# Kernel tuning notes

Hardware: AMD Instinct MI355X
Metric: run time of the kernel (lower is better)

Reference implementation:

```python
import math
import jax
import jax.numpy as jnp
from jax import lax

D_MODEL = 2048
BATCH = 2
SEQ = 4096
DEPTH = 4
DEC_BATCH = 32
DEC_SEQ = 4
PAST_LEN = 16384

N_BRANCH = 4
BRANCH_WIDTH = D_MODEL // 2
GLA_HEADS = 4
GLA_QK = BRANCH_WIDTH // 2
GLA_V = BRANCH_WIDTH
GLA_DK = GLA_QK // GLA_HEADS
GLA_DV = GLA_V // GLA_HEADS
GLA_GATE_RANK = 16
GLA_TAU = 16.0
GLA_CHUNK = 64
SWA_HEAD_DIM = 64
SWA_Q_HEADS = BRANCH_WIDTH // SWA_HEAD_DIM
SWA_KV_HEADS = 2
WINDOW = 128
SWA_BLOCK = 128
RWKV_HEAD = 64
RWKV_HEADS = BRANCH_WIDTH // RWKV_HEAD
RWKV_DECAY_RANK = 64
RWKV_A_RANK = 64
RWKV_GATE_RANK = 128
RWKV_SIZES = (BRANCH_WIDTH, BRANCH_WIDTH, BRANCH_WIDTH, RWKV_DECAY_RANK, RWKV_A_RANK, RWKV_GATE_RANK)
RWKV_COLS = 3 * BRANCH_WIDTH + RWKV_DECAY_RANK + RWKV_A_RANK + RWKV_GATE_RANK
MEM_TOKENS = 256
MEM_HEADS = 4
MEM_HEAD_DIM = BRANCH_WIDTH // MEM_HEADS
D_FF = -(-8 * D_MODEL // (3 * 256)) * 256
DEEPNORM_ALPHA = (2 * DEPTH) ** 0.25
DEEPNORM_BETA = (8 * DEPTH) ** -0.25
NEG = -1e30
IN_SIZES = (GLA_QK, GLA_QK, GLA_V, GLA_V, GLA_GATE_RANK,
            SWA_Q_HEADS * SWA_HEAD_DIM, SWA_KV_HEADS * SWA_HEAD_DIM, SWA_KV_HEADS * SWA_HEAD_DIM,
            RWKV_COLS, MEM_HEADS * MEM_HEAD_DIM, N_BRANCH * D_MODEL)


def _split(u, sizes):
    pts, acc = [], 0
    for s in sizes[:-1]:
        acc += s
        pts.append(acc)
    return jnp.split(u, pts, axis=-1)


def _heads(t, h):
    return t.reshape(t.shape[:-1] + (h, t.shape[-1] // h))


def layer_norm(x, g, b, eps=1e-5):
    xf = x.astype(jnp.float32)
    mu = xf.mean(-1, keepdims=True)
    var = jnp.mean(jnp.square(xf - mu), -1, keepdims=True)
    return ((xf - mu) * lax.rsqrt(var + eps) * g + b).astype(x.dtype)


def head_norm(o, g, b, eps):
    of = o.astype(jnp.float32)
    mu = of.mean(-1, keepdims=True)
    var = jnp.mean(jnp.square(of - mu), -1, keepdims=True)
    n = (of - mu) * lax.rsqrt(var + eps)
    return n.reshape(o.shape[:-2] + (-1,)) * g + b


def alibi_slopes():
    return 2.0 ** (-8.0 * jnp.arange(1, SWA_Q_HEADS + 1, dtype=jnp.float32) / SWA_Q_HEADS)


def sink_softmax(s, sink):
    m = jnp.maximum(s.max(-1, keepdims=True), sink)
    p = jnp.exp(s - m)
    return p / (p.sum(-1, keepdims=True) + jnp.exp(sink - m))


def gla_chunked(q, k, v, log_a, s0):
    B, L, H, _ = q.shape
    C = math.gcd(GLA_CHUNK, L)
    n = L // C

    def to_chunks(t):
        return t.reshape(B, n, C, H, t.shape[-1]).transpose(1, 0, 3, 2, 4)

    causal = jnp.tril(jnp.ones((C, C), dtype=bool))

    def step(S, inp):
        qi, ki, vi, ai = inp
        b = jnp.cumsum(ai, axis=-2)
        q_dec = qi * jnp.exp(b)
        att = jnp.einsum('bhtk,bhsk->bhts', q_dec, ki * jnp.exp(-b))
        att = jnp.where(causal, att, 0.0)
        o = jnp.einsum('bhts,bhsv->bhtv', att, vi) + jnp.einsum('bhtk,bhkv->bhtv', q_dec, S)
        b_last = b[:, :, -1:, :]
        S = (jnp.exp(b_last[:, :, 0, :])[..., None] * S
             + jnp.einsum('bhsk,bhsv->bhkv', ki * jnp.exp(b_last - b), vi))
        return S, o

    S, o = lax.scan(step, s0, (to_chunks(q), to_chunks(k), to_chunks(v), to_chunks(log_a)))
    return o.transpose(1, 0, 3, 2, 4).reshape(B, L, H, v.shape[-1]), S


def swa_banded(q, k, v, sinks):
    B, L, HQ, D = q.shape
    KV = k.shape[2]
    G = HQ // KV
    T = SWA_BLOCK
    nb = L // T
    qb = q.reshape(B, nb, T, KV, G, D)

    def with_prev(t):
        tb = t.reshape(B, nb, T, KV, D)
        prev = jnp.concatenate([jnp.zeros_like(tb[:, :1]), tb[:, :-1]], axis=1)
        return jnp.concatenate([prev, tb], axis=2)

    k2, v2 = with_prev(k), with_prev(v)
    s = jnp.einsum('bntkgd,bnskd->bnkgts', qb, k2).astype(jnp.float32) * SWA_HEAD_DIM ** -0.5
    dist = T + jnp.arange(T)[:, None] - jnp.arange(2 * T)[None, :]
    valid = (dist >= 0) & (dist <= WINDOW)
    valid = valid[None] & ((jnp.arange(nb) > 0)[:, None, None] | (jnp.arange(2 * T) >= T)[None, None, :])
    slopes = alibi_slopes().reshape(KV, G, 1, 1)
    s = jnp.where(valid[None, :, None, None], s - slopes * dist, NEG)
    p = sink_softmax(s, sinks.astype(jnp.float32).reshape(KV, G, 1, 1))
    o = jnp.einsum('bnkgts,bnskd->bntkgd', p.astype(v.dtype), v2)
    return o.reshape(B, L, HQ, D)


def swa_with_buffer(q, k, v, kbuf, vbuf, sinks):
    B, L, HQ, D = q.shape
    KV = k.shape[2]
    G = HQ // KV
    W = kbuf.shape[1]
    kc = jnp.concatenate([kbuf.astype(k.dtype), k], axis=1)
    vc = jnp.concatenate([vbuf.astype(v.dtype), v], axis=1)
    s = jnp.einsum('btkgd,bskd->bkgts', q.reshape(B, L, KV, G, D), kc).astype(jnp.float32) * SWA_HEAD_DIM ** -0.5
    dist = W + jnp.arange(L)[:, None] - jnp.arange(W + L)[None, :]
    valid = (dist >= 0) & (dist <= WINDOW)
    slopes = alibi_slopes().reshape(KV, G, 1, 1)
    s = jnp.where(valid, s - slopes * dist, NEG)
    p = sink_softmax(s, sinks.astype(jnp.float32).reshape(KV, G, 1, 1))
    o = jnp.einsum('bkgts,bskd->btkgd', p.astype(v.dtype), vc).reshape(B, L, HQ, D)
    return o, kc[:, L:], vc[:, L:]


def rwkv7_scan(r, w, k, v, kk, a, s0):
    def step(S, inp):
        rt, wt, kt, vt, kkt, at = inp
        S = (S * wt[:, :, None, :]
             - jnp.einsum('bhvk,bhk->bhv', S, kkt)[..., None] * (kkt * at)[:, :, None, :]
             + vt[..., None] * kt[:, :, None, :])
        return S, jnp.einsum('bhvk,bhk->bhv', S, rt)

    xs = tuple(t.transpose(1, 0, 2, 3) for t in (r, w, k, v, kk, a))
    S, y = lax.scan(step, s0, xs)
    return y.transpose(1, 0, 2, 3), S


def rwkv7_branch(ru, prev, s0, p):
    B, L, _ = ru.shape
    f32 = jnp.float32
    shifted = jnp.concatenate([prev.astype(ru.dtype), ru[:, :-1]], axis=1)
    xm = (ru + (shifted - ru) * p['rwkv_mu']).astype(f32)
    r, k, v, wd, ad, gd = _split(xm, RWKV_SIZES)
    log_w = -jax.nn.softplus(-(p['rwkv_w0'] + jnp.tanh(wd) @ p['rwkv_w2'])) - 0.5
    decay = jnp.exp(-jnp.exp(log_w))
    a = jax.nn.sigmoid(p['rwkv_a0'] + ad @ p['rwkv_a2'])
    g = jax.nn.sigmoid(gd) @ p['rwkv_g2']
    kk = _heads(k * p['rwkv_k_k'], RWKV_HEADS)
    kk = kk / jnp.maximum(jnp.sqrt(jnp.sum(kk * kk, axis=-1, keepdims=True)), 1e-12)
    k = k * (1.0 + (a - 1.0) * p['rwkv_k_a'])
    rh, kh, vh, ah, wh = (_heads(t, RWKV_HEADS) for t in (r, k, v, a, decay))
    y, S = rwkv7_scan(rh, wh, kh, vh, kk, ah, s0.astype(f32))
    y = head_norm(y, p['rwkv_ln_g'], p['rwkv_ln_b'], 64e-5)
    bonus = (jnp.sum(rh * kh * p['rwkv_r_k'], axis=-1, keepdims=True) * vh).reshape(B, L, BRANCH_WIDTH)
    out = (y + bonus) * g
    return out.astype(ru.dtype), S.astype(s0.dtype), ru[:, -1:]


def mem_attend(q, mk, mv):
    s = jnp.einsum('bthd,bmhd->bhtm', q, mk.astype(q.dtype)).astype(jnp.float32) * MEM_HEAD_DIM ** -0.5
    pr = jax.nn.softmax(s, axis=-1)
    return jnp.einsum('bhtm,bmhd->bthd', pr.astype(q.dtype), mv.astype(q.dtype))


def trunk_layer(h, p, mem_k, mem_v, gla_s0, rwkv_s0, rwkv_prev, swa_kbuf, swa_vbuf):
    B, L, _ = h.shape
    f32 = jnp.float32
    u = h @ p['w_in']
    gq, gk, gv, gr, ga, sq, sk, sv, ru, mq, gpre = _split(u, IN_SIZES)

    log_a = jax.nn.log_sigmoid((ga @ p['gla_a_up'] + p['gla_a_b']).astype(f32)) / GLA_TAU
    o_a, gla_s = gla_chunked(_heads(gq, GLA_HEADS).astype(f32) * GLA_DK ** -0.5,
                             _heads(gk, GLA_HEADS).astype(f32),
                             _heads(gv, GLA_HEADS).astype(f32),
                             _heads(log_a, GLA_HEADS), gla_s0.astype(f32))
    o_a = (head_norm(o_a, p['gla_norm_g'], p['gla_norm_b'], 1e-5) * jax.nn.silu(gr.astype(f32))).astype(h.dtype)

    q_b = _heads(sq, SWA_Q_HEADS)
    k_b = _heads(sk, SWA_KV_HEADS)
    v_b = _heads(sv, SWA_KV_HEADS)
    if swa_kbuf is None:
        o_b = swa_banded(q_b, k_b, v_b, p['swa_sinks'])
        new_kbuf, new_vbuf = k_b[:, L - WINDOW:], v_b[:, L - WINDOW:]
    else:
        o_b, new_kbuf, new_vbuf = swa_with_buffer(q_b, k_b, v_b, swa_kbuf, swa_vbuf, p['swa_sinks'])
    o_b = o_b.reshape(B, L, BRANCH_WIDTH).astype(h.dtype)

    o_c, rwkv_s, rwkv_last = rwkv7_branch(ru, rwkv_prev, rwkv_s0, p)

    o_m = mem_attend(_heads(mq, MEM_HEADS), mem_k, mem_v).reshape(B, L, BRANCH_WIDTH).astype(h.dtype)

    branches = jnp.stack([o_a, o_b, o_c.astype(h.dtype), o_m], axis=2)
    gate = jax.nn.sigmoid(gpre.reshape(B, L, N_BRANCH, D_MODEL) + p['gate_b'])
    merged = jnp.einsum('btnd,btnd->btd', gate, jnp.einsum('btnw,nwd->btnd', branches, p['w_branch']))
    x = layer_norm(DEEPNORM_ALPHA * h + merged @ p['w_out'], p['ln1_g'], p['ln1_b'])

    gg, uu = jnp.split(x @ p['w_gu'], 2, axis=-1)
    x = layer_norm(DEEPNORM_ALPHA * x + (jax.nn.silu(gg) * uu) @ p['w_down'], p['ln2_g'], p['ln2_b'])
    return x, new_kbuf, new_vbuf, gla_s, rwkv_s, rwkv_last


def setup_inputs(seed: int = 0) -> dict:
    key = jax.random.key(seed)
# ... rest of the reference not shown
```

## Files before the change

kernel.hip:

```cpp
#include <hip/hip_runtime.h>
#include <cstdio>
#include <cstdint>
#include <cstring>

#define LAS __attribute__((address_space(3)))
typedef unsigned short bf16_t;
typedef short bf16x8 __attribute__((ext_vector_type(8)));
typedef float f32x4 __attribute__((ext_vector_type(4)));
typedef float f32x2 __attribute__((ext_vector_type(2)));
typedef unsigned u32x4 __attribute__((ext_vector_type(4)));
typedef unsigned u32x2 __attribute__((ext_vector_type(2)));

constexpr int DM = 2048, NL = 4;
constexpr int PB = 2, PS = 4096, MP = PB * PS;
constexpr int SB = 32, SS = 4, MS = SB * SS;
constexpr int MT = MP + MS;
constexpr int MPAD = 8448;
constexpr int NIN = 16912, NINP = 17152;
constexpr int U_GQ = 0, U_GK = 512, U_GV = 1024, U_GR = 2048, U_GA = 3072, U_SQ = 3328, U_SK = 4352, U_SV = 4480, U_RU = 4608, U_MQ = 7936, U_GP = 8960;
constexpr int RWC = 3328, BW = 1024, DFF = 5632, MEMT = 256;
constexpr float ALPHA = 1.681792830507429f;

constexpr size_t O_YP = 0;
constexpr size_t O_YS = O_YP + (size_t)MP * DM;
// ... 832 lines not shown
            for (int kt = 0; kt < 10; ++kt) { f32x4 d;
                if (kt % 5 == 0) {
#pragma unroll
                    for (int k5 = 0; k5 < 5; ++k5) { const LAS bf16_t* kp = K_l + ((kt0 + kt + k5) * 16 + r) * 72 + q * 8; kfr[k5][0] = *(const LAS bf16x8*)kp; kfr[k5][1] = *(const LAS bf16x8*)(kp + 32); }
                    __builtin_amdgcn_sched_barrier(0); }
                d = mma16(kfr[kt % 5][0], qf0, (f32x4){0.f, 0.f, 0.f, 0.f}); d = mma16(kfr[kt % 5][1], qf1, d);
#pragma unroll
                for (int jj = 0; jj < 4; ++jj) { const int kl = (kt0 + kt) * 16 + q * 4 + jj, dist = i * 16 + r + 128 - kl;
                    const float v = (dist >= 0 && dist <= 128 && tok0 + kl >= 0) ? d[jj] * 0.125f - slope * (float)dist : -1e30f; d[jj] = v; mx = fmaxf(mx, v); }
                s[kt] = d; }
            mx = fmaxf(mx, __shfl_xor(mx, 16, 64)); mx = fmaxf(mx, __shfl_xor(mx, 32, 64));
            float sum = 0.f; bf16x8 pf[5];
#pragma unroll
            for (int kp = 0; kp < 5; ++kp) { f32x4 a = s[2 * kp], bq = s[2 * kp + 1];
#pragma unroll
                for (int jj = 0; jj < 4; ++jj) { a[jj] = __expf(a[jj] - mx); bq[jj] = __expf(bq[jj] - mx); sum += a[jj] + bq[jj]; }
                pf[kp] = pack_acc(a, bq); }
            sum += __shfl_xor(sum, 16, 64); sum += __shfl_xor(sum, 32, 64);
            const float inv = 1.0f / (sum + __expf(sink - mx));
            bf16_t* op = OB + qrow * BW + h * 64 + q * 4;
#pragma unroll
            for (int dt = 0; dt < 4; ++dt) { f32x4 o = (f32x4){0.f, 0.f, 0.f, 0.f}; bf16x8 vfr[5];
#pragma unroll
                for (int kp = 0; kp < 5; ++kp) vfr[kp] = *(const LAS bf16x8*)(VT_l + (dt * 16 + r) * 200 + (kt0 + 2 * kp) * 16 + q * 8);
                __builtin_amdgcn_sched_barrier(0);
#pragma unroll
                for (int kp = 0; kp < 5; ++kp) o = mma16(vfr[kp], pf[kp], o);
                u32x2 ov; ov.x = pk2(o[0] * inv, o[1] * inv); ov.y = pk2(o[2] * inv, o[3] * inv); *(u32x2*)(op + dt * 16) = ov; }
        }
        __syncthreads();
    }
}

__device__ __forceinline__ void ph_swa_sample(const Ctx& c, const bf16_t* __restrict__ U, const float* __restrict__ ck, const float* __restrict__ cv, const float* __restrict__ sinks, bf16_t* __restrict__ OB) {
    LAS bf16_t* K_l = (LAS bf16_t*)c.lds;
    LAS bf16_t* VT_l = K_l + 160 * 72;
    const int tid = c.tid, lane = c.lane, r = lane & 15, q = lane >> 4, w = c.wave;
    for (int u = c.bid; u < SB * 2; u += c.G) {
        const int sq = u >> 1, kvh = u & 1;
        for (int idx = tid; idx < 160 * 8; idx += 512) { const int kl = idx >> 3, c8 = idx & 7; float kx[8], vx[8];
#pragma unroll
            for (int e = 0; e < 8; ++e) { kx[e] = 0.f; vx[e] = 0.f; }
            if (kl < 128) { const size_t o = ((size_t)sq * 128 + kl) * 128 + kvh * 64 + c8 * 8; const f32x4 a = *(const f32x4*)(ck + o), b2 = *(const f32x4*)(ck + o + 4), c2 = *(const f32x4*)(cv + o), d2 = *(const f32x4*)(cv + o + 4);
                kx[0] = a[0]; kx[1] = a[1]; kx[2] = a[2]; kx[3] = a[3]; kx[4] = b2[0]; kx[5] = b2[1]; kx[6] = b2[2]; kx[7] = b2[3];
                vx[0] = c2[0]; vx[1] = c2[1]; vx[2] = c2[2]; vx[3] = c2[3]; vx[4] = d2[0]; vx[5] = d2[1]; vx[6] = d2[2]; vx[7] = d2[3]; }
            else if (kl < 132) { const bf16_t* ur = U + (size_t)(MP + sq * SS + kl - 128) * NINP; unpack8(*(const u32x4*)(ur + U_SK + kvh * 64 + c8 * 8), kx); unpack8(*(const u32x4*)(ur + U_SV + kvh * 64 + c8 * 8), vx); }
            *(LAS u32x4*)(K_l + kl * 72 + c8 * 8) = (u32x4){pk2(kx[0], kx[1]), pk2(kx[2], kx[3]), pk2(kx[4], kx[5]), pk2(kx[6], kx[7])};
            LAS bf16_t* vp = VT_l + (c8 * 8) * 168 + kperm_pos(kl);
#pragma unroll
            for (int e = 0; e < 8; ++e) vp[e * 168] = f2bf(vx[e]); }
        __syncthreads();
        if (w < 2) {
            const int h = kvh * 8 + w * 4 + (r >> 2), tk = r & 3; const size_t qrow = (size_t)(MP + sq * SS + tk);
            const float slope = exp2f(-0.5f * (float)(h + 1)), sink = sinks[h];
            const bf16x8 qf0 = *(const bf16x8*)(U + qrow * NINP + U_SQ + h * 64 + q * 8), qf1 = *(const bf16x8*)(U + qrow * NINP + U_SQ + h * 64 + 32 + q * 8);
            f32x4 s[10]; float mx = sink;
#pragma unroll
            for (int kt = 0; kt < 10; ++kt) { const LAS bf16_t* kp = K_l + (kt * 16 + r) * 72 + q * 8;
                f32x4 d = mma16(*(const LAS bf16x8*)kp, qf0, (f32x4){0.f, 0.f, 0.f, 0.f}); d = mma16(*(const LAS bf16x8*)(kp + 32), qf1, d);
#pragma unroll
                for (int jj = 0; jj < 4; ++jj) { const int kl = kt * 16 + q * 4 + jj, dist = 128 + tk - kl;
                    const float v = (dist >= 0 && dist <= 128) ? d[jj] * 0.125f - slope * (float)dist : -1e30f; d[jj] = v; mx = fmaxf(mx, v); }
                s[kt] = d; }
            mx = fmaxf(mx, __shfl_xor(mx, 16, 64)); mx = fmaxf(mx, __shfl_xor(mx, 32, 64));
            float sum = 0.f; bf16x8 pf[5];
#pragma unroll
            for (int kp = 0; kp < 5; ++kp) { f32x4 a = s[2 * kp], bq = s[2 * kp + 1];
#pragma unroll
                for (int jj = 0; jj < 4; ++jj) { a[jj] = __expf(a[jj] - mx); bq[jj] = __expf(bq[jj] - mx); sum += a[jj] + bq[jj]; }
                pf[kp] = pack_acc(a, bq); }
            sum += __shfl_xor(sum, 16, 64); sum += __shfl_xor(sum, 32, 64);
            const float inv = 1.0f / (sum + __expf(sink - mx));
            bf16_t* op = OB + qrow * BW + h * 64 + q * 4;
#pragma unroll
            for (int dt = 0; dt < 4; ++dt) { f32x4 o = (f32x4){0.f, 0.f, 0.f, 0.f};
#pragma unroll
                for (int kp = 0; kp < 5; ++kp) o = mma16(*(const LAS bf16x8*)(VT_l + (dt * 16 + r) * 168 + kp * 32 + q * 8), pf[kp], o);
                u32x2 ov; ov.x = pk2(o[0] * inv, o[1] * inv); ov.y = pk2(o[2] * inv, o[3] * inv); *(u32x2*)(op + dt * 16) = ov; }
        }
        __syncthreads();
    }
}

__device__ __forceinline__ void ph_lrw(const Ctx& c, const float* __restrict__ w2, const float* __restrict__ a2, const float* __restrict__ g2, bf16_t* __restrict__ LRW) {
    for (int idx = c.bid * 512 + c.tid; idx < NL * 256 * 1024; idx += c.G * 512) {
        const int ch = idx & 1023, j = (idx >> 10) & 255, l = idx >> 18;
        const float v = j < 64 ? w2[((size_t)l * 64 + j) * BW + ch] : (j < 128 ? a2[((size_t)l * 64 + j - 64) * BW + ch] : g2[((size_t)l * 128 + j - 128) * BW + ch]);
        LRW[((size_t)l * 1024 + ch) * 256 + j] = f2bf(v);
    }
}
constexpr int RWP_UNITS = (MP / 64) * 4 + SB * 4;
__device__ __forceinline__ void rwp_unit_info(int u, int& row0, int& ntok, int& hg, int& sq, bool& seq_first) {
    if (u < (MP / 64) * 4) { const int blk = u >> 2; hg = u & 3; row0 = blk * 64; ntok = 64; sq = -1; seq_first = (row0 % PS) == 0; }
    else { const int s = u - (MP / 64) * 4; sq = s >> 2; hg = s & 3; row0 = MP + sq * SS; ntok = SS; seq_first = true; }
}
__device__ __forceinline__ void ph_rwkv_pre(const Ctx& c, const bf16_t* __restrict__ U, const float* __restrict__ shift, const float* __restrict__ mu, const float* __restrict__ w0, const float* __restrict__ w2,
                                            const float* __restrict__ a0, const float* __restrict__ a2, const float* __restrict__ g2, const float* __restrict__ k_k, const float* __restrict__ k_a,
                                            const float* __restrict__ r_k, float* __restrict__ RW, bf16_t* __restrict__ RB, const bf16_t* __restrict__ LRW) {
    LAS bf16_t* P_l = (LAS bf16_t*)c.lds; LAS bf16_t* Kn_l = P_l + 4608; LAS bf16_t* Bn_l = Kn_l + 4608; LAS bf16_t* Q_l = Bn_l + 4608;
    LAS bf16_t* PT_l = Q_l + 4608; LAS bf16_t* BhT_l = PT_l + 4608; LAS bf16_t* KhT_l = BhT_l + 4608; LAS bf16_t* VT_l = KhT_l + 4608;
    LAS float* A_l = (LAS float*)(c.lds + 73728);
    LAS bf16_t* BmT_l = (LAS bf16_t*)(c.lds + 78848); LAS bf16_t* F_l = (LAS bf16_t*)(c.lds + 81920); LAS bf16_t* Tinv_l = (LAS bf16_t*)(c.lds + 84992);
    LAS bf16_t* PpT_l = (LAS bf16_t*)(c.lds + 88064);
    LAS bf16_t* BmpT_l = (LAS bf16_t*)(c.lds + 97280);
    LAS float* GC_l = (LAS float*)(c.lds + 100352);
    LAS float* lg_l = (LAS float*)(c.lds + 125952);
    LAS bf16_t* act_l = (LAS bf16_t*)c.lds;
    LAS bf16_t* wT_l = act_l + 64 * 264;
    LAS bf16_t* aT_l = wT_l + 64 * 72;
    LAS bf16_t* gT_l = aT_l + 64 * 72;
    LAS float* pre_l = (LAS float*)(c.lds + 73728);
    const int tid = c.tid, lane = c.lane, r = lane & 15, q = lane >> 4, w = c.wave;
    bf16_t* Gg = (bf16_t*)(RW + 6 * (size_t)MPAD * BW); bf16_t* BON = (bf16_t*)(RW + 7 * (size_t)MPAD * BW);
    for (int u = c.bid; u < RWP_UNITS; u += c.G) {
        int row0, ntok, hg, sq; bool seq_first; rwp_unit_info(u, row0, ntok, hg, sq, seq_first);
        const float* sh = sq >= 0 ? shift + (size_t)sq * RWC : nullptr;
        const int nstage = ntok == 64 ? 64 : 16;
        for (int idx = tid; idx < nstage * 32; idx += 512) {
            const int t = idx >> 5, c8 = idx & 31, cc = 3072 + c8 * 8; float val[8];
#pragma unroll
            for (int e2 = 0; e2 < 8; ++e2) val[e2] = 0.f;
            if (t < ntok) { const bf16_t* ur = U + (size_t)(row0 + t) * NINP + U_RU; float x[8], p[8];
                unpack8(*(const u32x4*)(ur + cc), x);
                if (!(t == 0 && seq_first)) unpack8(*(const u32x4*)(ur + cc - NINP), p);
                else if (sh) { const f32x4 s0v = *(const f32x4*)(sh + cc), s1v = *(const f32x4*)(sh + cc + 4); p[0] = s0v[0]; p[1] = s0v[1]; p[2] = s0v[2]; p[3] = s0v[3]; p[4] = s1v[0]; p[5] = s1v[1]; p[6] = s1v[2]; p[7] = s1v[3]; }
                else {
#pragma unroll
                    for (int e2 = 0; e2 < 8; ++e2) p[e2] = 0.f; }
                const f32x4 m0 = *(const f32x4*)(mu + cc), m1 = *(const f32x4*)(mu + cc + 4);
#pragma unroll
                for (int e2 = 0; e2 < 8; ++e2) { const float xm = x[e2] + (p[e2] - x[e2]) * (e2 < 4 ? m0[e2] : m1[e2 - 4]); val[e2] = c8 < 8 ? tanh_fast(xm) : (c8 < 16 ? xm : sigmoidf_(xm)); } }
            *(LAS u32x4*)(act_l + t * 264 + c8 * 8) = (u32x4){pk2(val[0], val[1]), pk2(val[2], val[3]), pk2(val[4], val[5]), pk2(val[6], val[7])};
        }
        __syncthreads();
        bf16x8 af[8];
        { const int tb = w & 3;
#pragma unroll
          for (int ks = 0; ks < 8; ++ks) af[ks] = *(const LAS bf16x8*)(act_l + (tb * 16 + r) * 264 + ks * 32 + q * 8); }
        __syncthreads();
#pragma unroll 1
        for (int hh = 0; hh < 4; ++hh) { const int h = hg * 4 + hh;
        { const int tb = w & 3, chf = w >> 2;
          if (tb * 16 < nstage) {
#pragma unroll
            for (int e2 = 0; e2 < 2; ++e2) { const int cb = chf * 2 + e2; f32x4 dw = (f32x4){0.f, 0.f, 0.f, 0.f}, da = dw, dg = dw;
                const bf16_t* wr = LRW + ((size_t)h * 64 + cb * 16 + r) * 256 + q * 8; bf16x8 wf[8];
#pragma unroll
                for (int ks = 0; ks < 8; ++ks) wf[ks] = *(const bf16x8*)(wr + ks * 32);
                __builtin_amdgcn_sched_barrier(0);
#pragma unroll
                for (int ks = 0; ks < 2; ++ks) { dw = mma16(wf[ks], af[ks], dw); da = mma16(wf[2 + ks], af[2 + ks], da); }
#pragma unroll
                for (int ks = 0; ks < 4; ++ks) dg = mma16(wf[4 + ks], af[4 + ks], dg);
                const int o = (tb * 16 + r) * 68 + cb * 16 + q * 4;
                *(LAS f32x4*)(pre_l + o) = dw; *(LAS f32x4*)(pre_l + 64 * 68 + o) = da; *(LAS f32x4*)(pre_l + 2 * 64 * 68 + o) = dg; } } }
        __syncthreads();
        const int t = tid >> 3, cg = tid & 7, c0 = h * 64 + cg * 8, sc = t >> 4;
        float rr[8], k2[8], kap[8], bet[8], nlw[8];
        { float vx[8], gg[8], kkr[8]; float ss = 0.f, rk = 0.f;
          if (t < ntok) {
            const size_t row = (size_t)(row0 + t); const bf16_t* ur = U + row * NINP + U_RU; const bool fst = (t == 0 && seq_first);
            float kx[8];
#pragma unroll
            for (int part = 0; part < 3; ++part) { const int cc = part * 1024 + c0; float x[8], p[8];
                unpack8(*(const u32x4*)(ur + cc), x);
                if (!fst) unpack8(*(const u32x4*)(ur + cc - NINP), p);
// ... 407 lines not shown
#pragma unroll 1
        for (int z = 0; z < 4; ++z) { const f32x4 o = skinny_one<BW, BW, BW>(c, BR + ((size_t)z * MPAD + MP) * BW, W + ((size_t)z * DM + s * 16) * BW, s + z);
            const u32x2 gp = *(const u32x2*)(U + row * NINP + U_GP + z * DM + col); const f32x4 gb = *(const f32x4*)(gate_b + z * DM + col);
            tot[0] += sigmoidf_(__uint_as_float(gp.x << 16) + gb[0]) * o[0]; tot[1] += sigmoidf_(__uint_as_float(gp.x & 0xffff0000u) + gb[1]) * o[1];
            tot[2] += sigmoidf_(__uint_as_float(gp.y << 16) + gb[2]) * o[2]; tot[3] += sigmoidf_(__uint_as_float(gp.y & 0xffff0000u) + gb[3]) * o[3]; }
        *(u32x2*)(MGB + row * DM + col) = pk4(tot); }
}
template <int K> __device__ __forceinline__ void ph_sk_res(const Ctx& c, int base, int ncu, const bf16_t* __restrict__ A, const bf16_t* __restrict__ W, const bf16_t* __restrict__ R, bf16_t* __restrict__ Y) {
    const int r = c.lane & 15, q = c.lane >> 4, w = c.wave;
    SKINNY_LOOP(DM / 16) { const f32x4 o = skinny_one<K, K, K>(c, A + (size_t)MP * K, W + (size_t)(s * 16) * K, s);
        const size_t off = (size_t)(MP + w * 16 + r) * DM + s * 16 + q * 4; const u32x2 rr = *(const u32x2*)(R + off);
        const f32x4 rv = (f32x4){__uint_as_float(rr.x << 16), __uint_as_float(rr.x & 0xffff0000u), __uint_as_float(rr.y << 16), __uint_as_float(rr.y & 0xffff0000u)};
        *(u32x2*)(Y + off) = pk4(rv * ALPHA + o); }
}
__device__ __forceinline__ void ph_sk_gu(const Ctx& c, int base, int ncu, const bf16_t* __restrict__ X1B, const bf16_t* __restrict__ W, bf16_t* __restrict__ ACT) {
    const int r = c.lane & 15, q = c.lane >> 4, w = c.wave;
    SKINNY_LOOP(DFF / 16) { const int t = s >> 3, j0 = (s & 7) * 16; f32x4 o[2];
        skinny_pair<DM, DM, DM>(c, X1B + (size_t)MP * DM, W + (size_t)(t * 256 + j0) * DM, W + (size_t)(t * 256 + 128 + j0) * DM, o, s);
        f32x4 v;
#pragma unroll
        for (int j = 0; j < 4; ++j) v[j] = o[0][j] * sigmoidf_(o[0][j]) * o[1][j];
        *(u32x2*)(ACT + (size_t)(MP + w * 16 + r) * DFF + t * 128 + j0 + q * 4) = pk4(v); }
}
#undef SKINNY_LOOP

constexpr int LDS_BAR_OFF = 147456;
constexpr int LDS_BYTES = LDS_BAR_OFF + 64;
struct Args { const float* in[37]; float* out; unsigned char* ws; };

typedef pg8::Gemm<DM, DM, DM, 2, 8, NL, 1, false, 0, 0, (long)DM * DM, 0> GemmMem;
typedef pg8::Gemm<DM, DM, DM, MP / 256, NINP / 256> GemmIn;
typedef pg8::Gemm<NINP, 1024, 256, PS / 256, 1, 8, 4, false, (long)PS * NINP, 256, 256 * 1024, 256> GemmScore;
typedef pg8::Gemm<256, 256, 256, PS / 256, 1, 8, 4, false, (long)4 * 4096 * 256, (long)4096 * 256, 4 * 65536, 65536> GemmPV;
typedef pg8::Gemm<BW, BW, BW, MP / 256, DM / 256, 4, 1, true, (long)MPAD * BW, 0, (long)DM * BW, 0> GemmBranch;
typedef pg8::Gemm<DM, DM, DM, MP / 256, DM / 256> GemmOut;
typedef pg8::Gemm<DM, DM, DM, MP / 256, 2 * DFF / 256> GemmGU;
typedef pg8::Gemm<DFF, DFF, DFF, MP / 256, DM / 256> GemmDown;
template <class GT> __device__ __forceinline__ GT mk_gemm(const Ctx& c, const bf16_t* A, const bf16_t* B) { GT g; g.A = A; g.B = B; g.G = c.G; g.c = c.bid; return g; }

template <int OFF> __device__ __forceinline__ unsigned long long karg_u64(unsigned long long kargs) {
    unsigned long long p; asm volatile("s_load_dwordx2 %0, %1, %2\n\ts_waitcnt lgkmcnt(0)" : "=s"(p) : "s"(kargs), "n"(OFF) : "memory"); return p;
}
#define GPTR(T, x) ((T*)(__attribute__((address_space(1))) T*)(x))
#define INP(k) GPTR(const float, karg_u64<(k) * 8>(kargs))
#define OUTP() GPTR(float, karg_u64<37 * 8>(kargs))
#define WSP() GPTR(unsigned char, karg_u64<38 * 8>(kargs))

__global__ void __launch_bounds__(512, 2) mega_fwd(Args a_unused) {
    extern __shared__ __attribute__((aligned(16))) unsigned char lds_raw[];
    const unsigned long long kargs = (unsigned long long)__builtin_amdgcn_kernarg_segment_ptr();
    Ctx c0; c0.tid = threadIdx.x; c0.lane = c0.tid & 63; c0.wave = __builtin_amdgcn_readfirstlane(c0.tid >> 6); c0.bid = blockIdx.x; c0.G = gridDim.x; c0.lds = (LAS unsigned char*)lds_raw;
    if (c0.tid < 4) ((LAS unsigned*)(c0.lds + LDS_BAR_OFF))[c0.tid] = 0u;
    __syncthreads();
    const XcdBarrier bar = xcd_barrier_post((unsigned*)(WSP() + WS_CTL), (volatile LAS unsigned*)(c0.lds + LDS_BAR_OFF));

#define WPREP_LAYER(cc_, L_) do { unsigned char* ws_ = WSP(); \
      ph_wprep(cc_, INP(10) + (size_t)(L_) * DM * NIN, (bf16_t*)(ws_ + WS_WIN) + (size_t)(L_) * NINP * DM, DM, NIN, NINP, 1, 1, 0, 0); \
      ph_wprep(cc_, INP(29) + (size_t)(L_) * 4 * BW * DM, (bf16_t*)(ws_ + WS_WBR) + (size_t)(L_) * 4 * DM * BW, BW, DM, DM, 0, 4, (size_t)BW * DM, (size_t)DM * BW); \
      ph_wprep(cc_, INP(30) + (size_t)(L_) * DM * DM, (bf16_t*)(ws_ + WS_WOUT) + (size_t)(L_) * DM * DM, DM, DM, DM, 0, 1, 0, 0); \
      ph_wprep(cc_, INP(33) + (size_t)(L_) * DM * 2 * DFF, (bf16_t*)(ws_ + WS_WGU) + (size_t)(L_) * 2 * DFF * DM, DM, 2 * DFF, 2 * DFF, 2, 1, 0, 0); \
      ph_wprep(cc_, INP(34) + (size_t)(L_) * DFF * DM, (bf16_t*)(ws_ + WS_WDN) + (size_t)(L_) * DM * DFF, DFF, DM, DM, 0, 1, 0, 0); } while (0)
    { const Ctx c = fresh(c0); unsigned char* ws = WSP();
      ph_wprep(c, INP(28), (bf16_t*)(ws + WS_WMEM), DM, DM, DM, 0, NL, (size_t)DM * DM, (size_t)DM * DM);
      WPREP_LAYER(c, 0);
      ph_lrw(c, INP(19), INP(21), INP(22), (bf16_t*)(ws + WS_LRW));
      ph_xprep(c, INP(0), INP(1), INP(2), (float*)nullptr, (bf16_t*)(ws + WS_HB), (bf16_t*)(ws + WS_MEMB)); }
    xcd_barrier(bar);
    { const Ctx c = fresh(c0); unsigned char* ws = WSP(); float* out = OUTP();
      GemmMem g = mk_gemm<GemmMem>(c, (const bf16_t*)(ws + WS_MEMB), (const bf16_t*)(ws + WS_WMEM));
      pg8::EpiMem E; E.outK = out + O_MKP; E.outV = out + O_MVP; E.kb = (bf16_t*)(ws + WS_MKB); E.vt = (bf16_t*)(ws + WS_MVT); pg8::gemm_phase<GemmMem, pg8::EpiMem, true, true>(c.lds, c.tid, g, E); }

    for (int l = 0; l < NL; ++l) {
        { const Ctx c = fresh(c0); unsigned char* ws = WSP();
          GemmIn g = mk_gemm<GemmIn>(c, (const bf16_t*)(ws + WS_HB), (const bf16_t*)(ws + WS_WIN) + (size_t)l * NINP * DM);
          pg8::EpiBf16 E; E.O = (bf16_t*)(ws + WS_U); E.zs = 0; E.ldc = NINP; E.pad = 0; pg8::gemm_phase<GemmIn, pg8::EpiBf16, true, true>(c.lds, c.tid, g, E); }
        { const Ctx c = fresh(c0); unsigned char* ws = WSP(); ph_sk_in(c, c.G > 192 ? 96 : 0, c.G > 192 ? c.G - 96 : c.G, (const bf16_t*)(ws + WS_HB), (const bf16_t*)(ws + WS_WIN) + (size_t)l * NINP * DM, (bf16_t*)(ws + WS_U)); }
        xcd_barrier(bar);
        { const Ctx c = fresh(c0); unsigned char* ws = WSP(); float* out = OUTP(); const bf16_t* U = (const bf16_t*)(ws + WS_U); bf16_t* BR = (bf16_t*)(ws + WS_BR);
          (void)out; (void)BR;
          ph_gla_pre(c, U, INP(12) + (size_t)l * 16 * 512, INP(13) + (size_t)l * 512, (bf16_t*)(ws + WS_GLQD), (bf16_t*)(ws + WS_GLKH), (bf16_t*)(ws + WS_GLE), (bf16_t*)(ws + WS_GLVT), (float*)(ws + WS_GLGC)); }
        { const Ctx c = fresh(c0); unsigned char* ws = WSP();
          ph_rwkv_pre(c, (const bf16_t*)(ws + WS_U), INP(9) + (size_t)l * SB * RWC, INP(17) + (size_t)l * RWC, INP(18) + (size_t)l * BW, INP(19) + (size_t)l * 64 * BW, INP(20) + (size_t)l * BW, INP(21) + (size_t)l * 64 * BW,
                       INP(22) + (size_t)l * 128 * BW, INP(23) + (size_t)l * BW, INP(24) + (size_t)l * BW, INP(25) + (size_t)l * BW, (float*)(ws + WS_RW), (bf16_t*)(ws + WS_RB), (const bf16_t*)(ws + WS_LRW) + (size_t)l * 1024 * 256); }
        { const Ctx c = fresh(c0); unsigned char* ws = WSP();
          GemmScore g = mk_gemm<GemmScore>(c, (const bf16_t*)(ws + WS_U) + U_MQ, (const bf16_t*)(ws + WS_MKB) + (size_t)l * 512 * 1024); g.c = (c.bid + c.G / 2) % c.G;
          pg8::EpiScore E; E.SC = (float*)(ws + WS_SC); pg8::gemm_phase<GemmScore, pg8::EpiScore, true, true>(c.lds, c.tid, g, E); }
        xcd_barrier(bar);
        { const Ctx c = fresh(c0); unsigned char* ws = WSP(); float* out = OUTP();
          ph_rwkv_seq(c, 64, (const bf16_t*)(ws + WS_RB), INP(8) + (size_t)l * SB * 16 * 4096, out + O_RWP + (size_t)l * PB * 16 * 4096, out + O_RWS + (size_t)l * SB * 16 * 4096,
                      (bf16_t*)(ws + WS_RAW) + (size_t)MPAD * BW); }
        { const Ctx c = fresh(c0); unsigned char* ws = WSP(); float* out = OUTP();
          ph_gla_seq(c, 32, (const bf16_t*)(ws + WS_GLQD), (const bf16_t*)(ws + WS_GLKH), (const bf16_t*)(ws + WS_GLE), (const bf16_t*)(ws + WS_GLVT), (const float*)(ws + WS_GLGC),
                     INP(7) + (size_t)l * SB * 4 * 32768, out + O_GLAP + (size_t)l * PB * 4 * 32768, out + O_GLAS + (size_t)l * SB * 4 * 32768, (bf16_t*)(ws + WS_RAW)); }
        if ((c0.bid < 32 || c0.bid >= 96) && c0.G > 96) {
        { Ctx c = fresh(c0); c.bid = c.bid < 32 ? c.bid : c.bid - 64; c.G = c.G - 64; unsigned char* ws = WSP(); ph_softmax256(c, (const float*)(ws + WS_SC), (bf16_t*)(ws + WS_PB), 8 * 4096); }
        { Ctx c = fresh(c0); c.bid = c.bid < 32 ? c.bid : c.bid - 64; c.G = c.G - 64; unsigned char* ws = WSP(); ph_swa_prompt(c, (const bf16_t*)(ws + WS_U), INP(16) + (size_t)l * 16, (bf16_t*)(ws + WS_BR) + (size_t)MPAD * BW); }
        { Ctx c = fresh(c0); c.bid = c.bid < 32 ? c.bid : c.bid - 64; c.G = c.G - 64; unsigned char* ws = WSP();
          ph_swa_sample(c, (const bf16_t*)(ws + WS_U), INP(3) + (size_t)l * SB * 16384, INP(4) + (size_t)l * SB * 16384, INP(16) + (size_t)l * 16, (bf16_t*)(ws + WS_BR) + (size_t)MPAD * BW); }
        { Ctx c = fresh(c0); c.bid = c.bid < 32 ? c.bid : c.bid - 64; c.G = c.G - 64; unsigned char* ws = WSP();
          ph_memattn_sample(c, 64, (const bf16_t*)(ws + WS_U), INP(5) + (size_t)l * SB * MEMT * 1024, INP(6) + (size_t)l * SB * MEMT * 1024, (bf16_t*)(ws + WS_BR) + (size_t)3 * MPAD * BW); }
        { Ctx c = fresh(c0); c.bid = c.bid < 32 ? c.bid : c.bid - 64; c.G = c.G - 64; unsigned char* ws = WSP();
          ph_copy_outs(c, (const bf16_t*)(ws + WS_U), INP(3) + (size_t)l * SB * 16384, INP(4) + (size_t)l * SB * 16384, OUTP(), l); }
          if (l + 1 < NL) { Ctx c = fresh(c0); const int sd = c.bid < 32 ? c.bid : c.bid - 64; c.G = 2 * (c.G - 64) + 96;
            c.bid = 2 * sd; WPREP_LAYER(c, l + 1); c.bid = 2 * sd + 1; WPREP_LAYER(c, l + 1); }
        } else if (l + 1 < NL && c0.G > 96) { Ctx c = fresh(c0); const int nside2 = 2 * (c.G - 64); c.G = nside2 + 96;
          if (c0.bid < 64) { c.bid = nside2 + 2 * (c0.bid - 32); WPREP_LAYER(c, l + 1); c.bid = nside2 + 2 * (c0.bid - 32) + 1; WPREP_LAYER(c, l + 1); }
          else { c.bid = nside2 + 64 + (c0.bid - 64); WPREP_LAYER(c, l + 1); }
        }
        xcd_barrier(bar);
        { const Ctx c = fresh(c0); unsigned char* ws = WSP(); ph_rwkv_fin(c, (const float*)(ws + WS_RW), INP(26) + (size_t)l * BW, INP(27) + (size_t)l * BW, (const bf16_t*)(ws + WS_RAW) + (size_t)MPAD * BW, (bf16_t*)(ws + WS_BR) + (size_t)2 * MPAD * BW); }
        { const Ctx c = fresh(c0); unsigned char* ws = WSP(); ph_gla_fin(c, (const bf16_t*)(ws + WS_U), INP(14) + (size_t)l * BW, INP(15) + (size_t)l * BW, (const bf16_t*)(ws + WS_RAW), (bf16_t*)(ws + WS_BR)); }
        { const Ctx c = fresh(c0); unsigned char* ws = WSP();
          GemmPV g = mk_gemm<GemmPV>(c, (const bf16_t*)(ws + WS_PB), (const bf16_t*)(ws + WS_MVT) + (size_t)l * 8 * 65536);
          pg8::EpiPV E; E.O = (bf16_t*)(ws + WS_BR) + (size_t)3 * MPAD * BW; pg8::gemm_phase<GemmPV, pg8::EpiPV, true, true>(c.lds, c.tid, g, E); }
        xcd_barrier(bar);
        { const Ctx c = fresh(c0); unsigned char* ws = WSP();
          GemmBranch g = mk_gemm<GemmBranch>(c, (const bf16_t*)(ws + WS_BR), (const bf16_t*)(ws + WS_WBR) + (size_t)l * 4 * DM * BW);
          pg8::EpiMerge E; E.MG = (float*)(ws + WS_MG); E.MGB = (bf16_t*)(ws + WS_MGB); E.U = (const bf16_t*)(ws + WS_U); E.gate_b = INP(11) + (size_t)l * 4 * DM; pg8::gemm_phase<GemmBranch, pg8::EpiMerge, true, true>(c.lds, c.tid, g, E); }
        { const Ctx c = fresh(c0); unsigned char* ws = WSP(); ph_sk_merge(c, 0, c.G, (const bf16_t*)(ws + WS_BR), (const bf16_t*)(ws + WS_WBR) + (size_t)l * 4 * DM * BW, (const bf16_t*)(ws + WS_U), INP(11) + (size_t)l * 4 * DM, (bf16_t*)(ws + WS_MGB)); }
        xcd_barrier(bar);
        { const Ctx c = fresh(c0); unsigned char* ws = WSP();
          GemmOut g = mk_gemm<GemmOut>(c, (const bf16_t*)(ws + WS_MGB), (const bf16_t*)(ws + WS_WOUT) + (size_t)l * DM * DM);
          pg8::EpiRes E; E.R = (const bf16_t*)(ws + WS_HB); E.Y = (bf16_t*)(ws + WS_Y); pg8::gemm_phase<GemmOut, pg8::EpiRes, true, true>(c.lds, c.tid, g, E); }
        { const Ctx c = fresh(c0); unsigned char* ws = WSP(); ph_sk_res<DM>(c, c.G > 192 ? 128 : 0, c.G > 192 ? c.G - 128 : c.G, (const bf16_t*)(ws + WS_MGB), (const bf16_t*)(ws + WS_WOUT) + (size_t)l * DM * DM, (const bf16_t*)(ws + WS_HB), (bf16_t*)(ws + WS_Y)); }
        xcd_barrier(bar);
        { const Ctx c = fresh(c0); unsigned char* ws = WSP(); ph_ln(c, (const bf16_t*)(ws + WS_Y), INP(31) + (size_t)l * DM, INP(32) + (size_t)l * DM, (float*)nullptr, (bf16_t*)(ws + WS_X1B), nullptr, MT, 0); }
        xcd_barrier(bar);
        { const Ctx c = fresh(c0); unsigned char* ws = WSP();
          GemmGU g = mk_gemm<GemmGU>(c, (const bf16_t*)(ws + WS_X1B), (const bf16_t*)(ws + WS_WGU) + (size_t)l * 2 * DFF * DM);
          pg8::EpiSwiGLU E; E.O = (bf16_t*)(ws + WS_ACT); pg8::gemm_phase<GemmGU, pg8::EpiSwiGLU, true, true>(c.lds, c.tid, g, E); }
        { const Ctx c = fresh(c0); unsigned char* ws = WSP(); ph_sk_gu(c, c.G > 192 ? 128 : 0, c.G > 192 ? c.G - 128 : c.G, (const bf16_t*)(ws + WS_X1B), (const bf16_t*)(ws + WS_WGU) + (size_t)l * 2 * DFF * DM, (bf16_t*)(ws + WS_ACT)); }
        xcd_barrier(bar);
        { const Ctx c = fresh(c0); unsigned char* ws = WSP();
          GemmDown g = mk_gemm<GemmDown>(c, (const bf16_t*)(ws + WS_ACT), (const bf16_t*)(ws + WS_WDN) + (size_t)l * DM * DFF);
          pg8::EpiRes E; E.R = (const bf16_t*)(ws + WS_X1B); E.Y = (bf16_t*)(ws + WS_Y); pg8::gemm_phase<GemmDown, pg8::EpiRes, true, true>(c.lds, c.tid, g, E); }
        { const Ctx c = fresh(c0); unsigned char* ws = WSP(); ph_sk_res<DFF>(c, 0, c.G, (const bf16_t*)(ws + WS_ACT), (const bf16_t*)(ws + WS_WDN) + (size_t)l * DM * DFF, (const bf16_t*)(ws + WS_X1B), (bf16_t*)(ws + WS_Y)); }
        xcd_barrier(bar);
        { const Ctx c = fresh(c0); unsigned char* ws = WSP(); float* out = OUTP(); ph_ln(c, (const bf16_t*)(ws + WS_Y), INP(35) + (size_t)l * DM, INP(36) + (size_t)l * DM, (float*)nullptr, (bf16_t*)(ws + WS_HB), l == NL - 1 ? out : nullptr, MT, MT); }
        xcd_barrier(bar);
    }
}

extern "C" void kernel_launch(void* const* d_in, const int* in_sizes, int n_in, void* d_out, int out_size, void* d_ws, size_t ws_size, hipStream_t stream) {
    static int grid = 0;
    if (grid == 0) {
        if (n_in != 37 || (size_t)out_size != O_END || ws_size < WS_END) { fprintf(stderr, "kernel_launch: unexpected sizes (n_in %d out %d ws %zu need %zu)\n", n_in, out_size, ws_size, (size_t)WS_END); grid = -1; return; }
        int dev = 0, cus = 0;
        if (hipGetDevice(&dev) != hipSuccess || hipDeviceGetAttribute(&cus, hipDeviceAttributeMultiprocessorCount, dev) != hipSuccess) { grid = -1; return; }
        if (hipFuncSetAttribute((const void*)mega_fwd, hipFuncAttributeMaxDynamicSharedMemorySize, LDS_BYTES) != hipSuccess) { fprintf(stderr, "kernel_launch: hipFuncSetAttribute failed\n"); grid = -1; return; }
        int per_cu = 0;
        if (hipOccupancyMaxActiveBlocksPerMultiprocessor(&per_cu, (const void*)mega_fwd, 512, LDS_BYTES) != hipSuccess || per_cu < 1) { fprintf(stderr, "kernel_launch: occupancy query says %d\n", per_cu); }
        (void)hipGetLastError();
        grid = cus;
    }
    if (grid < 0) return;
    (void)hipMemsetAsync((unsigned char*)d_ws + WS_CTL, 0, XCD_BAR_WORDS * sizeof(unsigned), stream);
    Args a; memset(&a, 0, sizeof a);
    for (int i = 0; i < 37; ++i) a.in[i] = (const float*)d_in[i];
    a.out = (float*)d_out; a.ws = (unsigned char*)d_ws;
    hipLaunchKernelGGL(mega_fwd, dim3(grid), dim3(512), LDS_BYTES, stream, a);
}
```

Baseline: 8.232 ms.

## Fuse prompt memory cross-attention score, softmax and PV into one phase

```diff
diff --git a/kernel.hip b/kernel.hip
--- a/kernel.hip
+++ b/kernel.hip
@@ -938,6 +938,82 @@
     }
 }
 
+__device__ __forceinline__ void ph_memattn_prompt(const Ctx& c, const bf16_t* __restrict__ U, const bf16_t* __restrict__ MKB, const bf16_t* __restrict__ MVT, bf16_t* __restrict__ OB) {
+    LAS bf16_t* buf = (LAS bf16_t*)c.lds;
+    const int tid = c.tid, lane = c.lane, r = lane & 15, q = lane >> 4, w = c.wave;
+    for (int u = c.bid; u < PB * 4 * 32; u += c.G) {
+        const int b = u >> 7, h = (u >> 5) & 3, qb = u & 31;
+        const size_t qrow = (size_t)b * PS + qb * 128 + w * 16 + r;
+        const bf16_t* kg = MKB + (size_t)(b * 256) * 1024 + h * 256;
+        const bf16_t* vg = MVT + (size_t)(b * 4 + h) * 65536;
+        const bf16_t* qg = U + qrow * NINP + U_MQ + h * 256 + q * 8;
+        bf16x8 qn0 = *(const bf16x8*)qg, qn1 = *(const bf16x8*)(qg + 32);
+        u32x4 st[4];
+#pragma unroll
+        for (int i = 0; i < 4; ++i) { const int p = tid + 512 * i; st[i] = *(const u32x4*)(kg + (size_t)(p >> 3) * 1024 + (p & 7) * 8); }
+        f32x4 s[16];
+#pragma unroll
+        for (int mt = 0; mt < 16; ++mt) s[mt] = (f32x4){0.f, 0.f, 0.f, 0.f};
+        __syncthreads();
+#pragma unroll 1
+        for (int ck = 0; ck < 4; ++ck) {
+            LAS bf16_t* kb = buf + (ck & 1) * 18432;
+#pragma unroll
+            for (int i = 0; i < 4; ++i) { const int p = tid + 512 * i; *(LAS u32x4*)(kb + (p >> 3) * 72 + (p & 7) * 8) = st[i]; }
+            __syncthreads();
+            const bf16x8 qc0 = qn0, qc1 = qn1;
+            if (ck < 3) { qn0 = *(const bf16x8*)(qg + (ck + 1) * 64); qn1 = *(const bf16x8*)(qg + (ck + 1) * 64 + 32);
+#pragma unroll
+                for (int i = 0; i < 4; ++i) { const int p = tid + 512 * i; st[i] = *(const u32x4*)(kg + (size_t)(p >> 3) * 1024 + (ck + 1) * 64 + (p & 7) * 8); } }
+#pragma unroll
+            for (int m2 = 0; m2 < 16; m2 += 2) { bf16x8 kf[2][2];
+#pragma unroll
+                for (int j = 0; j < 2; ++j) { kf[j][0] = *(const LAS bf16x8*)(kb + ((m2 + j) * 16 + r) * 72 + q * 8); kf[j][1] = *(const LAS bf16x8*)(kb + ((m2 + j) * 16 + r) * 72 + 32 + q * 8); }
+                __builtin_amdgcn_sched_barrier(0);
+#pragma unroll
+                for (int j = 0; j < 2; ++j) { s[m2 + j] = mma16(kf[j][0], qc0, s[m2 + j]); s[m2 + j] = mma16(kf[j][1], qc1, s[m2 + j]); } }
+        }
+#pragma unroll
+        for (int i = 0; i < 4; ++i) { const int p = tid + 512 * i; st[i] = *(const u32x4*)(vg + (size_t)(p >> 5) * 256 + (p & 31) * 8); }
+        float mx = -3.0e38f;
+#pragma unroll
+        for (int mt = 0; mt < 16; ++mt)
+#pragma unroll
+            for (int jj = 0; jj < 4; ++jj) { s[mt][jj] *= 0.0625f; mx = fmaxf(mx, s[mt][jj]); }
+        mx = fmaxf(mx, __shfl_xor(mx, 16, 64)); mx = fmaxf(mx, __shfl_xor(mx, 32, 64));
+        float sum = 0.f; bf16x8 pf[8];
+#pragma unroll
+        for (int kp = 0; kp < 8; ++kp) { f32x4 a = s[2 * kp], b2 = s[2 * kp + 1];
+#pragma unroll
+            for (int jj = 0; jj < 4; ++jj) { a[jj] = __expf(a[jj] - mx); b2[jj] = __expf(b2[jj] - mx); sum += a[jj] + b2[jj]; }
+            pf[kp] = pack_acc(a, b2); }
+        sum += __shfl_xor(sum, 16, 64); sum += __shfl_xor(sum, 32, 64);
+        const float inv = 1.0f / sum;
+        bf16_t* op = OB + qrow * BW + h * 256 + q * 4;
+#pragma unroll 1
+        for (int cv = 0; cv < 4; ++cv) {
+            LAS bf16_t* vb = buf + (cv & 1) * 18432;
+#pragma unroll
+            for (int i = 0; i < 4; ++i) { const int p = tid + 512 * i, m0 = (p & 31) * 8; LAS bf16_t* d0 = vb + (p >> 5) * 264;
+                *(LAS u32x2*)(d0 + kperm_pos(m0)) = (u32x2){st[i].x, st[i].y}; *(LAS u32x2*)(d0 + kperm_pos(m0 + 4)) = (u32x2){st[i].z, st[i].w}; }
+            __syncthreads();
+            if (cv < 3) {
+#pragma unroll
+                for (int i = 0; i < 4; ++i) { const int p = tid + 512 * i; st[i] = *(const u32x4*)(vg + (size_t)((cv + 1) * 64 + (p >> 5)) * 256 + (p & 31) * 8); } }
+#pragma unroll
+            for (int dt = 0; dt < 4; ++dt) { bf16x8 vf[8];
+#pragma unroll
+                for (int kp = 0; kp < 8; ++kp) vf[kp] = *(const LAS bf16x8*)(vb + (dt * 16 + r) * 264 + kp * 32 + q * 8);
+                __builtin_amdgcn_sched_barrier(0);
+                f32x4 o = (f32x4){0.f, 0.f, 0.f, 0.f};
+#pragma unroll
+                for (int kp = 0; kp < 8; ++kp) o = mma16(vf[kp], pf[kp], o);
+                u32x2 ov; ov.x = pk2(o[0] * inv, o[1] * inv); ov.y = pk2(o[2] * inv, o[3] * inv); *(u32x2*)(op + (cv * 4 + dt) * 16) = ov; }
+        }
+        __syncthreads();
+    }
+}
+
 __device__ __forceinline__ void ph_lrw(const Ctx& c, const float* __restrict__ w2, const float* __restrict__ a2, const float* __restrict__ g2, bf16_t* __restrict__ LRW) {
     for (int idx = c.bid * 512 + c.tid; idx < NL * 256 * 1024; idx += c.G * 512) {
         const int ch = idx & 1023, j = (idx >> 10) & 255, l = idx >> 18;
@@ -1511,9 +1587,7 @@
         { const Ctx c = fresh(c0); unsigned char* ws = WSP();
           ph_rwkv_pre(c, (const bf16_t*)(ws + WS_U), INP(9) + (size_t)l * SB * RWC, INP(17) + (size_t)l * RWC, INP(18) + (size_t)l * BW, INP(19) + (size_t)l * 64 * BW, INP(20) + (size_t)l * BW, INP(21) + (size_t)l * 64 * BW,
                        INP(22) + (size_t)l * 128 * BW, INP(23) + (size_t)l * BW, INP(24) + (size_t)l * BW, INP(25) + (size_t)l * BW, (float*)(ws + WS_RW), (bf16_t*)(ws + WS_RB), (const bf16_t*)(ws + WS_LRW) + (size_t)l * 1024 * 256); }
-        { const Ctx c = fresh(c0); unsigned char* ws = WSP();
-          GemmScore g = mk_gemm<GemmScore>(c, (const bf16_t*)(ws + WS_U) + U_MQ, (const bf16_t*)(ws + WS_MKB) + (size_t)l * 512 * 1024); g.c = (c.bid + c.G / 2) % c.G;
-          pg8::EpiScore E; E.SC = (float*)(ws + WS_SC); pg8::gemm_phase<GemmScore, pg8::EpiScore, true, true>(c.lds, c.tid, g, E); }
+        { const Ctx c = fresh(c0); unsigned char* ws = WSP(); ph_memattn_prompt(c, (const bf16_t*)(ws + WS_U), (const bf16_t*)(ws + WS_MKB) + (size_t)l * 512 * 1024, (const bf16_t*)(ws + WS_MVT) + (size_t)l * 8 * 65536, (bf16_t*)(ws + WS_BR) + (size_t)3 * MPAD * BW); }
         xcd_barrier(bar);
         { const Ctx c = fresh(c0); unsigned char* ws = WSP(); float* out = OUTP();
           ph_rwkv_seq(c, 64, (const bf16_t*)(ws + WS_RB), INP(8) + (size_t)l * SB * 16 * 4096, out + O_RWP + (size_t)l * PB * 16 * 4096, out + O_RWS + (size_t)l * SB * 16 * 4096,
@@ -1522,7 +1596,6 @@
           ph_gla_seq(c, 32, (const bf16_t*)(ws + WS_GLQD), (const bf16_t*)(ws + WS_GLKH), (const bf16_t*)(ws + WS_GLE), (const bf16_t*)(ws + WS_GLVT), (const float*)(ws + WS_GLGC),
                      INP(7) + (size_t)l * SB * 4 * 32768, out + O_GLAP + (size_t)l * PB * 4 * 32768, out + O_GLAS + (size_t)l * SB * 4 * 32768, (bf16_t*)(ws + WS_RAW)); }
         if ((c0.bid < 32 || c0.bid >= 96) && c0.G > 96) {
-        { Ctx c = fresh(c0); c.bid = c.bid < 32 ? c.bid : c.bid - 64; c.G = c.G - 64; unsigned char* ws = WSP(); ph_softmax256(c, (const float*)(ws + WS_SC), (bf16_t*)(ws + WS_PB), 8 * 4096); }
         { Ctx c = fresh(c0); c.bid = c.bid < 32 ? c.bid : c.bid - 64; c.G = c.G - 64; unsigned char* ws = WSP(); ph_swa_prompt(c, (const bf16_t*)(ws + WS_U), INP(16) + (size_t)l * 16, (bf16_t*)(ws + WS_BR) + (size_t)MPAD * BW); }
         { Ctx c = fresh(c0); c.bid = c.bid < 32 ? c.bid : c.bid - 64; c.G = c.G - 64; unsigned char* ws = WSP();
           ph_swa_sample(c, (const bf16_t*)(ws + WS_U), INP(3) + (size_t)l * SB * 16384, INP(4) + (size_t)l * SB * 16384, INP(16) + (size_t)l * 16, (bf16_t*)(ws + WS_BR) + (size_t)MPAD * BW); }
@@ -1539,9 +1612,6 @@
         xcd_barrier(bar);
         { const Ctx c = fresh(c0); unsigned char* ws = WSP(); ph_rwkv_fin(c, (const float*)(ws + WS_RW), INP(26) + (size_t)l * BW, INP(27) + (size_t)l * BW, (const bf16_t*)(ws + WS_RAW) + (size_t)MPAD * BW, (bf16_t*)(ws + WS_BR) + (size_t)2 * MPAD * BW); }
         { const Ctx c = fresh(c0); unsigned char* ws = WSP(); ph_gla_fin(c, (const bf16_t*)(ws + WS_U), INP(14) + (size_t)l * BW, INP(15) + (size_t)l * BW, (const bf16_t*)(ws + WS_RAW), (bf16_t*)(ws + WS_BR)); }
-        { const Ctx c = fresh(c0); unsigned char* ws = WSP();
-          GemmPV g = mk_gemm<GemmPV>(c, (const bf16_t*)(ws + WS_PB), (const bf16_t*)(ws + WS_MVT) + (size_t)l * 8 * 65536);
-          pg8::EpiPV E; E.O = (bf16_t*)(ws + WS_BR) + (size_t)3 * MPAD * BW; pg8::gemm_phase<GemmPV, pg8::EpiPV, true, true>(c.lds, c.tid, g, E); }
         xcd_barrier(bar);
         { const Ctx c = fresh(c0); unsigned char* ws = WSP();
           GemmBranch g = mk_gemm<GemmBranch>(c, (const bf16_t*)(ws + WS_BR), (const bf16_t*)(ws + WS_WBR) + (size_t)l * 4 * DM * BW);
```

Result: no change. 8.111 ms (-1.5%).
